# Optimization experiments

Hardware: AMD Instinct MI355X
Metric: run time of the kernel (lower is better)

## Reference

```python
"""Two layers of a hybrid autoregressive decoder trunk.

Layer i uses token mixer (i mod 2): layer 0 is a causal multi-scale pooling mixer
(PoolFormer style), layer 1 is MoBA block-sparse attention with learned top-k block
choice and a T5 relative-position bias. Every mixer is followed by a dense squared-ReLU
MLP. Every sub-layer is pre-RMSNorm, adaLN-modulated (shift, scale, gate) by a
per-sequence conditioning vector c, and added to the residual stream. A final RMSNorm
is applied at the end.

Inputs:  x (BATCH, SEQ, D_MODEL) float32, c (BATCH, D_MODEL) float32, plus parameters.
Output:  (BATCH, SEQ, D_MODEL).
"""
import math
import jax, jax.numpy as jnp
from jax import lax

D_MODEL = 1024
BATCH = 4
SEQ = 8192
DEPTH = 2

N_MIXERS = 2
N_POOL_LAYERS = (DEPTH + 1) // 2
N_MOBA_LAYERS = DEPTH // 2
POOL_WINDOWS = (2, 4, 8, 16)
N_POOL_GROUPS = len(POOL_WINDOWS)
POOL_GROUP = D_MODEL // N_POOL_GROUPS
HEAD_DIM = 64
N_HEADS = D_MODEL // HEAD_DIM
MOBA_BLOCK = 256
MOBA_TOPK = 3
Q_CHUNK = 128
NUM_BUCKETS = 32
MAX_DISTANCE = 1024
D_FF = 4 * D_MODEL
EPS = 1e-6


def rmsnorm(x, g):
    xf = x.astype(jnp.float32)
    y = xf * lax.rsqrt(jnp.mean(xf * xf, axis=-1, keepdims=True) + EPS)
    return (y * g.astype(jnp.float32)).astype(x.dtype)


def modulate(h, shift, scale):
    return h * (1 + scale[:, None, :]) + shift[:, None, :]


def t5_bucket(dist):
    """Causal (unidirectional) T5 bucket of a non-negative int32 distance."""
    max_exact = NUM_BUCKETS // 2
    nf = jnp.maximum(dist, 1).astype(jnp.float32)
    large = max_exact + (jnp.log(nf / max_exact) / math.log(MAX_DISTANCE / max_exact)
                         * (NUM_BUCKETS - max_exact)).astype(jnp.int32)
    large = jnp.minimum(large, NUM_BUCKETS - 1)
    return jnp.where(dist < max_exact, dist, large)


def pool_mixer(h, w_pool, pool_scale):
    """Causal multi-scale pooling: per channel group g, trailing mean over POOL_WINDOWS[g]
    positions (count excludes positions before the sequence start) minus the token,
    then a per-group linear map and a per-channel scale."""
    B, S, D = h.shape
    hf = h.astype(jnp.float32)
    cs = jnp.concatenate([jnp.zeros((B, 1, D), jnp.float32), jnp.cumsum(hf, axis=1)], axis=1)
    t = jnp.arange(S)
    groups = []
    for g, w in enumerate(POOL_WINDOWS):
        sl = slice(g * POOL_GROUP, (g + 1) * POOL_GROUP)
        cs_g = cs[:, :, sl]
        lo = jnp.maximum(t + 1 - w, 0)
        win_sum = cs_g[:, 1:] - jnp.take(cs_g, lo, axis=1)
        cnt = jnp.minimum(t + 1, w).astype(jnp.float32)[None, :, None]
        groups.append(win_sum / cnt - hf[:, :, sl])
    pooled = jnp.stack(groups, axis=2)
    y = jnp.einsum('bsgi,gio->bsgo', pooled, w_pool.astype(jnp.float32)).reshape(B, S, D)
    return (y * pool_scale.astype(jnp.float32)).astype(h.dtype)


def moba_attention(h, w_qkv, w_o, rel_bias):
    """MoBA: per head, each query scores every fully-past key block by q . mean(k_block),
    keeps the top min(3, #past blocks) plus its own block (causal inside), and attends
    over the gathered blocks' keys/values with a T5 relative-position bias."""
    B, S, D = h.shape
    H, Dh, BL = N_HEADS, HEAD_DIM, MOBA_BLOCK
    qkv = h @ w_qkv
    q, k, v = jnp.split(qkv, 3, axis=-1)
    q = q.reshape(B, S, H, Dh).transpose(0, 2, 1, 3)
    k = k.reshape(B, S, H, Dh).transpose(0, 2, 1, 3)
    v = v.reshape(B, S, H, Dh).transpose(0, 2, 1, 3)
    nb = -(-S // BL)
    pad = nb * BL - S
    kb = jnp.pad(k, ((0, 0), (0, 0), (0, pad), (0, 0))).reshape(B, H, nb, BL, Dh)
    vb = jnp.pad(v, ((0, 0), (0, 0), (0, pad), (0, 0))).reshape(B, H, nb, BL, Dh)
    kmean = jnp.mean(kb.astype(jnp.float32), axis=3)
    top = min(MOBA_TOPK, nb - 1)
    scale = HEAD_DIM ** -0.5
    rb = rel_bias.astype(jnp.float32)
    rbT = rb.T
    bi = jnp.arange(B)[:, None, None]
    hi = jnp.arange(H)[None, :, None]
    hi4 = jnp.arange(H)[None, :, None, None]
    n_chunks = S // Q_CHUNK

    def chunk_fn(ci):
        s0 = ci * Q_CHUNK
        qf = lax.dynamic_slice_in_dim(q, s0, Q_CHUNK, axis=2).astype(jnp.float32)
        tq = s0 + jnp.arange(Q_CHUNK)
        own = s0 // BL
        k_own = lax.dynamic_index_in_dim(kb, own, axis=2, keepdims=False)
        v_own = lax.dynamic_index_in_dim(vb, own, axis=2, keepdims=False)
        dist_own = tq[:, None] - (own * BL + jnp.arange(BL))[None, :]
        bias_own = rb[t5_bucket(jnp.maximum(dist_own, 0))].transpose(2, 0, 1)[None]
        logit_own = jnp.einsum('bhqd,bhkd->bhqk', qf, k_own.astype(jnp.float32)) * scale + bias_own
        logit_own = jnp.where((dist_own >= 0)[None, None], logit_own, -jnp.inf)
        logits = []
        sel = []
        if top > 0:
            gate = jnp.einsum('bhqd,bhnd->bhqn', qf, kmean)
            past = jnp.arange(nb) < own
            gate = jnp.where(past[None, None, None], gate, -jnp.inf)
            _, idx = lax.top_k(gate, top)
            for r in range(top):
                idx_r = idx[..., r]
                k_sel = kb[bi, hi, idx_r]
                kpos = idx_r[..., None] * BL + jnp.arange(BL)
                dist = tq[None, None, :, None] - kpos
                bias_r = rbT[hi4, t5_bucket(jnp.maximum(dist, 0))]
                lg = jnp.einsum('bhqd,bhqkd->bhqk', qf, k_sel.astype(jnp.float32)) * scale + bias_r
                lg = jnp.where((idx_r < own)[..., None], lg, -jnp.inf)
                logits.append(lg)
                sel.append(idx_r)
        logits.append(logit_own)
        p = jax.nn.softmax(jnp.concatenate(logits, axis=-1), axis=-1)
        out = jnp.einsum('bhqk,bhkd->bhqd', p[..., top * BL:], v_own.astype(jnp.float32))
        for r in range(top):
            v_sel = vb[bi, hi, sel[r]]
            out = out + jnp.einsum('bhqk,bhqkd->bhqd', p[..., r * BL:(r + 1) * BL],
                                   v_sel.astype(jnp.float32))
        return out.astype(h.dtype)

    o = lax.map(chunk_fn, jnp.arange(n_chunks))
    o = o.transpose(1, 0, 3, 2, 4).reshape(B, S, D)
    return o @ w_o


def squared_relu_mlp(h, w_up, w_down):
    a = jax.nn.relu(h @ w_up)
    return (a * a) @ w_down


def setup_inputs(seed: int = 0) -> dict:
    key = jax.random.key(seed)
    ks = jax.random.split(key, 16)
    f32 = jnp.float32
    D = D_MODEL
    nrm = lambda k, shape, s: jax.random.normal(k, shape, f32) * s
    return {
        "x": nrm(ks[0], (BATCH, SEQ, D), 1.0),
        "c": nrm(ks[1], (BATCH, D), 1.0),
        "rel_bias": nrm(ks[2], (NUM_BUCKETS, N_HEADS), 0.5),
        "w_mod": nrm(ks[3], (DEPTH, D, 6 * D), 0.5 * D ** -0.5),
        "b_mod": nrm(ks[4], (DEPTH, 6 * D), 0.02),
        "norm_mix": 1.0 + nrm(ks[5], (DEPTH, D), 0.02),
        "norm_mlp": 1.0 + nrm(ks[6], (DEPTH, D), 0.02),
        "w_pool": nrm(ks[7], (N_POOL_LAYERS, N_POOL_GROUPS, POOL_GROUP, POOL_GROUP), POOL_GROUP ** -0.5),
        "pool_scale": 1.0 + nrm(ks[8], (N_POOL_LAYERS, D), 0.05),
        "w_qkv": nrm(ks[9], (N_MOBA_LAYERS, D, 3 * D), D ** -0.5),
        "w_o": nrm(ks[10], (N_MOBA_LAYERS, D, D), D ** -0.5),
        "w_up": nrm(ks[11], (DEPTH, D, D_FF), D ** -0.5),
        "w_down": nrm(ks[12], (DEPTH, D_FF, D), D_FF ** -0.5),
        "norm_final": 1.0 + nrm(ks[13], (D,), 0.02),
    }


def reference(x, c, rel_bias, w_mod, b_mod, norm_mix, norm_mlp, w_pool, pool_scale,
              w_qkv, w_o, w_up, w_down, norm_final):
    c_act = jax.nn.silu(c)
    for i in range(DEPTH):
        mod = c_act @ w_mod[i] + b_mod[i]
        sh1, sc1, g1, sh2, sc2, g2 = jnp.split(mod, 6, axis=-1)
        h = modulate(rmsnorm(x, norm_mix[i]), sh1, sc1)
        if i % N_MIXERS == 0:
            y = pool_mixer(h, w_pool[i // N_MIXERS], pool_scale[i // N_MIXERS])
        else:
            y = moba_attention(h, w_qkv[i // N_MIXERS], w_o[i // N_MIXERS], rel_bias)
        x = x + g1[:, None, :] * y
        h = modulate(rmsnorm(x, norm_mlp[i]), sh2, sc2)
        x = x + g2[:, None, :] * squared_relu_mlp(h, w_up[i], w_down[i])
    return rmsnorm(x, norm_final)
```

## Files before the change

### kernel.hip

```cpp
#include <hip/hip_runtime.h>
#include <utility>
#include <cstdio>
#include <cstdint>

__device__ __forceinline__ float shx(float v, int m, int lane) { return __builtin_bit_cast(float, __builtin_amdgcn_ds_bpermute((lane ^ m) << 2, __builtin_bit_cast(int, v))); }
__device__ __forceinline__ unsigned shup(unsigned v, int o, int lane) { return (unsigned)__builtin_amdgcn_ds_bpermute(((lane - o) & 63) << 2, (int)v); }
__device__ __forceinline__ size_t hm_off(size_t row, int b, int h) { return (row + (size_t)(15 * b + h) * 8192) * 64; }
__device__ __forceinline__ int lane_id() { unsigned z = 0u; asm volatile("" : "+s"(z)); return (int)__builtin_amdgcn_mbcnt_hi(~0u, __builtin_amdgcn_mbcnt_lo(~0u, z)); }

namespace pg8 {
#define PG8_LAS __attribute__((address_space(3)))
#define PG8_GAS __attribute__((address_space(1)))
typedef unsigned short bf16_t;
typedef short bf16x8 __attribute__((ext_vector_type(8)));
typedef float f32x4 __attribute__((ext_vector_type(4)));
typedef unsigned u32x4 __attribute__((ext_vector_type(4)));
constexpr int BM = 256, BK = 64, HALF = 128, HTB = HALF * BK * 2, STAGE_BYTES = 8 * HTB, NXCD = 8, WGM = 8;

__host__ __device__ __forceinline__ int lds_byte(int r, int c) { const int st = (r >> 4) * 2 + (c >> 5), rr = r & 15, cc = c & 31, ob = rr * 64 + cc * 2; return st * 1024 + (ob ^ (((ob >> 9) & 1) << 5)); }
__host__ __device__ __forceinline__ void stage_rc(int b, int& R, int& C) { const int st = b / 1024, sb = b % 1024, swz = sb ^ (((sb >> 9) & 1) << 5); R = (st >> 1) * 16 + swz / 64; C = (st & 1) * 32 + (swz % 64) / 2; }
__host__ __device__ __forceinline__ int perm32(int rho) { const int n = rho >> 4, i = rho & 15; return 8 * (i >> 2) + 4 * n + (i & 3); }

struct Unit { int pm, pn; };
struct Gemm { const PG8_GAS bf16_t* A; const PG8_GAS bf16_t* Bt; int M, N, K, lda, a_pn_off, a_tileb; };

struct StaticOrder {
    int nM, nN, nwg, G, c;
    __host__ __device__ void init(int M, int N, int G_, int c_) { nM = M / BM; nN = N / BM; nwg = nM * nN; G = G_; c = c_; }
    __host__ __device__ bool next(int i, Unit& u) const {
        const long L = (long)i * G + c; if (L >= nwg) return false;
        int wgid = (int)L; { const int q = nwg / NXCD, r = nwg % NXCD, xcd = wgid % NXCD, off = wgid / NXCD; wgid = (xcd < r ? xcd * (q + 1) : r * (q + 1) + (xcd - r) * q) + off; }
        const int nig = WGM * nN, gid = wgid / nig, fm = gid * WGM, gsz = (nM - fm) < WGM ? (nM - fm) : WGM;
        u.pm = fm + ((wgid % nig) % gsz); u.pn = (wgid % nig) / gsz; return true;
    }
};

__device__ __forceinline__ unsigned cvt_pk_bf16(float lo, float hi) { unsigned r; asm volatile("v_cvt_pk_bf16_f32 %0, %1, %2" : "=v"(r) : "v"(lo), "v"(hi)); return r; }

constexpr int SEQ_ = 8192;
constexpr float EPS_ = 1e-6f;
constexpr float C2_ = 0.125f * 1.4426950408889634f;


__device__ __forceinline__ float row_rstd(const PG8_GAS float* SS, int row, int fq, int fr) {
    const f32x4 s4 = *(const PG8_GAS f32x4*)(SS + (size_t)row * 16 + 4 * fq);
    float s = (s4[0] + s4[1]) + (s4[2] + s4[3]);
    const int ln = fq * 16 + fr; s += shx(s, 16, ln); s += shx(s, 32, ln);
    return rsqrtf(s * (1.0f / 1024.0f) + EPS_);
}

constexpr int RSTD_TAB_OFF = 132096;
__device__ __forceinline__ void fill_rstd_tab(PG8_LAS unsigned char* ldsbase, int par, const PG8_GAS float* SS, int pm, int wid, int lane) {
    if (lane < 32) { const int r = wid * 32 + lane; const PG8_GAS f32x4* p = (const PG8_GAS f32x4*)(SS + (size_t)(pm * BM + r) * 16);
        const f32x4 a = p[0], b = p[1], c = p[2], d = p[3];
        const float g0 = (a[0] + a[1]) + (a[2] + a[3]), g1 = (b[0] + b[1]) + (b[2] + b[3]), g2 = (c[0] + c[1]) + (c[2] + c[3]), g3 = (d[0] + d[1]) + (d[2] + d[3]);
        ((PG8_LAS float*)(ldsbase + RSTD_TAB_OFF + par * 1024))[r] = rsqrtf(((g0 + g1) + (g2 + g3)) * (1.0f / 1024.0f) + EPS_); }
}
__device__ __forceinline__ f32x4 bf_lo4(const u32x4& w) { return (f32x4){__builtin_bit_cast(float, w.x << 16), __builtin_bit_cast(float, w.x & 0xffff0000u), __builtin_bit_cast(float, w.y << 16), __builtin_bit_cast(float, w.y & 0xffff0000u)}; }
__device__ __forceinline__ f32x4 bf_hi4(const u32x4& w) { return (f32x4){__builtin_bit_cast(float, w.z << 16), __builtin_bit_cast(float, w.z & 0xffff0000u), __builtin_bit_cast(float, w.w << 16), __builtin_bit_cast(float, w.w & 0xffff0000u)}; }
struct EpiRes {
    static constexpr bool PERM = true, NEEDS_RSTD = false;
    const PG8_GAS bf16_t* Rb; PG8_GAS bf16_t* Xb; const PG8_GAS float* gate; const PG8_GAS float* cscale; const PG8_GAS float* gnext; const PG8_GAS float* scn; PG8_GAS bf16_t* XN; PG8_GAS float* SS;
    __device__ __forceinline__ void operator()(f32x4 (&acc)[2][2][4][2], const Unit& u, int wr, int wc, int fr, int fq) const {
        const int b = u.pm >> 5, colb = u.pn * BM + wc * 32 + 8 * fq, row0 = u.pm * BM + wr * 64 + fr;
        float ssq[2][4];
#pragma unroll
        for (int bj = 0; bj < 2; ++bj) {
            f32x4 gt[2], cs[2];
#pragma unroll
            for (int n = 0; n < 2; ++n) { const int col = colb + bj * HALF + 4 * n;
                f32x4 gv = *(const PG8_GAS f32x4*)(gate + b * 6144 + col); if (cscale) gv = gv * *(const PG8_GAS f32x4*)(cscale + col); gt[n] = gv;
                const f32x4 sc = *(const PG8_GAS f32x4*)(scn + b * 6144 + col); cs[n] = *(const PG8_GAS f32x4*)(gnext + col) * (sc + 1.0f); }
#pragma unroll
            for (int ai = 0; ai < 2; ++ai)
#pragma unroll
                for (int m = 0; m < 4; ++m) { const size_t off = ((size_t)(u.pm * 4 + u.pn) * 256 + (wr * 64 + fr + ai * HALF + m * 16)) * 256 + (wc * 32 + 8 * fq + bj * HALF);
                    const u32x4 rw = *(const PG8_GAS u32x4*)(Rb + off); const f32x4 r0 = bf_lo4(rw), r1 = bf_hi4(rw);
                    const f32x4 y0 = r0 + gt[0] * acc[ai][bj][m][0], y1 = r1 + gt[1] * acc[ai][bj][m][1];
                    u32x4 xw; xw.x = cvt_pk_bf16(y0[0], y0[1]); xw.y = cvt_pk_bf16(y0[2], y0[3]); xw.z = cvt_pk_bf16(y1[0], y1[1]); xw.w = cvt_pk_bf16(y1[2], y1[3]);
                    *(PG8_GAS u32x4*)(Xb + off) = xw;
                    const f32x4 x0 = bf_lo4(xw), x1 = bf_hi4(xw);
                    const float q = (x0[0] * x0[0] + x0[1] * x0[1]) + (x0[2] * x0[2] + x0[3] * x0[3]) + (x1[0] * x1[0] + x1[1] * x1[1]) + (x1[2] * x1[2] + x1[3] * x1[3]);
                    ssq[ai][m] = (bj == 0) ? q : ssq[ai][m] + q;
                    const f32x4 a0 = x0 * cs[0], a1 = x1 * cs[1]; u32x4 w; w.x = cvt_pk_bf16(a0[0], a0[1]); w.y = cvt_pk_bf16(a0[2], a0[3]); w.z = cvt_pk_bf16(a1[0], a1[1]); w.w = cvt_pk_bf16(a1[2], a1[3]);
                    *(PG8_GAS u32x4*)(XN + off) = w;
                }
        }
#pragma unroll
        for (int ai = 0; ai < 2; ++ai)
#pragma unroll
            for (int m = 0; m < 4; ++m) { float q = ssq[ai][m]; q += shx(q, 16, fq * 16 + fr); q += shx(q, 32, fq * 16 + fr); if (fq == 0) SS[(size_t)(row0 + ai * HALF + m * 16) * 16 + u.pn * 4 + wc] = q; }
    }
};

struct EpiFinal {
    static constexpr bool PERM = true, NEEDS_RSTD = false;
    const PG8_GAS bf16_t* R; PG8_GAS float* OUT; const PG8_GAS float* gate; const PG8_GAS float* gfin; PG8_GAS float* SS; PG8_GAS unsigned* cnt;
    __device__ __forceinline__ void operator()(f32x4 (&acc)[2][2][4][2], const Unit& u, int wr, int wc, int fr_, int fq_) const {
        int fr = fr_, fq = fq_; asm volatile("" : "+v"(fr), "+v"(fq));
        const int b = u.pm >> 5, colb = u.pn * BM + wc * 32 + 8 * fq, row0 = u.pm * BM + wr * 64 + fr, ln = fq * 16 + fr;
        float ssq[2][4];
#pragma unroll
        for (int bj = 0; bj < 2; ++bj) {
            const f32x4 gt0 = *(const PG8_GAS f32x4*)(gate + b * 6144 + colb + bj * HALF), gt1 = *(const PG8_GAS f32x4*)(gate + b * 6144 + colb + bj * HALF + 4);
#pragma unroll
            for (int ai = 0; ai < 2; ++ai)
#pragma unroll
                for (int m = 0; m < 4; ++m) { const size_t off = (size_t)(row0 + ai * HALF + m * 16) * 1024 + colb + bj * HALF;
                    const u32x4 rw = *(const PG8_GAS u32x4*)(R + ((size_t)(u.pm * 4 + u.pn) * 256 + (wr * 64 + fr + ai * HALF + m * 16)) * 256 + (wc * 32 + 8 * fq + bj * HALF));
                    const f32x4 x0 = bf_lo4(rw) + gt0 * acc[ai][bj][m][0], x1 = bf_hi4(rw) + gt1 * acc[ai][bj][m][1];
                    acc[ai][bj][m][0] = x0; acc[ai][bj][m][1] = x1;
                    const float q = (x0[0] * x0[0] + x0[1] * x0[1]) + (x0[2] * x0[2] + x0[3] * x0[3]) + (x1[0] * x1[0] + x1[1] * x1[1]) + (x1[2] * x1[2] + x1[3] * x1[3]);
                    ssq[ai][m] = (bj == 0) ? q : ssq[ai][m] + q;
                    asm volatile("" : "+v"(acc[ai][bj][m][0]), "+v"(acc[ai][bj][m][1]), "+v"(ssq[ai][m]));
                    if (m & 1) asm volatile("" ::: "memory"); }
        }
#pragma unroll
        for (int ai = 0; ai < 2; ++ai)
#pragma unroll
            for (int m = 0; m < 4; ++m) { float q = ssq[ai][m]; q += shx(q, 16, ln); q += shx(q, 32, ln);
                if (fq == 0) __hip_atomic_store(SS + (size_t)(row0 + ai * HALF + m * 16) * 16 + u.pn * 4 + wc, q, __ATOMIC_RELAXED, __HIP_MEMORY_SCOPE_AGENT); }
        asm volatile("s_waitcnt vmcnt(0)" ::: "memory");
        PG8_GAS unsigned* c = cnt + 64 * u.pm;
        if (ln == 0) (void)__hip_atomic_fetch_add(c, 1u, __ATOMIC_RELAXED, __HIP_MEMORY_SCOPE_AGENT);
        for (unsigned sp = 0; sp < (1u << 22); ++sp) { if ((unsigned)__builtin_amdgcn_readfirstlane((int)__hip_atomic_load(c, __ATOMIC_RELAXED, __HIP_MEMORY_SCOPE_AGENT)) >= 32u) break; __builtin_amdgcn_s_sleep(2); }
        int row1 = row0, colc = colb; asm volatile("" : "+v"(row1), "+v"(colc));
        float rs[2][4];
#pragma unroll
        for (int ai = 0; ai < 2; ++ai)
#pragma unroll
            for (int m = 0; m < 4; ++m) { const PG8_GAS float* sp4 = SS + (size_t)(row1 + ai * HALF + m * 16) * 16 + 4 * fq;
                float t = (__hip_atomic_load(sp4, __ATOMIC_RELAXED, __HIP_MEMORY_SCOPE_AGENT) + __hip_atomic_load(sp4 + 1, __ATOMIC_RELAXED, __HIP_MEMORY_SCOPE_AGENT))
                        + (__hip_atomic_load(sp4 + 2, __ATOMIC_RELAXED, __HIP_MEMORY_SCOPE_AGENT) + __hip_atomic_load(sp4 + 3, __ATOMIC_RELAXED, __HIP_MEMORY_SCOPE_AGENT));
                t += shx(t, 16, ln); t += shx(t, 32, ln); rs[ai][m] = rsqrtf(t * (1.0f / 1024.0f) + EPS_); }
#pragma unroll
        for (int bj = 0; bj < 2; ++bj) {
            const f32x4 g0 = *(const PG8_GAS f32x4*)(gfin + colc + bj * HALF), g1 = *(const PG8_GAS f32x4*)(gfin + colc + bj * HALF + 4);
#pragma unroll
// ... 58 lines not shown
            if (t == 1) {
#pragma unroll
                for (int o = 1; o < 16; o <<= 1) {
#pragma unroll
                    for (int j = 0; j < 4; ++j) { cs0[j] += shx(cs0[j], o, fq * 16 + fr); cs1[j] += shx(cs1[j], o, fq * 16 + fr); } }
                if (fr == 0) { PG8_GAS float* kp = KMP + ((size_t)u.pm * 2 + wr) * 1024 + colt + bj * HALF; *(f32x4*)kp = cs0; *(PG8_GAS f32x4*)(kp + 4) = cs1; }
            }
        }
    }
};

template <class Epi, class Sched, bool ALIGN_EPI>
__device__ __forceinline__ void gemm_phase(PG8_LAS unsigned char* lds, const Gemm g, const Sched& S, const Epi& E_, int wave_id) {
    Epi E = E_;
    int tid = wave_id * 64 + lane_id(); asm volatile("" : "+v"(tid));
    const int wid = __builtin_amdgcn_readfirstlane(tid >> 6), lane = tid & 63, wr = wid >> 2, wc = wid & 3, fr = lane & 15, fq = lane >> 4;
    const int K = g.K, nt = K / BK, lda = g.lda;
    unsigned voffA[2], voffB[2];
#pragma unroll
    for (int i = 0; i < 2; ++i) { int R, C; stage_rc(tid * 16 + i * 8192, R, C); const int Rb = Epi::PERM ? ((R & ~31) + perm32(R & 31)) : R;
        voffA[i] = (unsigned)(R * lda + C) * 2u; voffB[i] = (unsigned)(Rb * K + C) * 2u; }
    const size_t kstep = (size_t)(BK * 2);
    const size_t hstepA = (size_t)HALF * lda * 2, tstepA = (g.a_tileb == 512) ? 2 * hstepA : (size_t)(K / 256) * g.a_tileb, hstepB = (size_t)HALF * K * 2, tstepB = 2 * hstepB;
    const size_t tileb = (size_t)g.a_tileb;
#define PG8_KOFF(t) ((size_t)((t) >> 2) * tileb + (size_t)((t) & 3) * 128)
    const unsigned ldsw = (unsigned)wid * 1024u;
    const int aoff = lds_byte(wr * 64 + fr, fq * 8), boff = lds_byte(wc * 32 + fr, fq * 8);
#define PG8_SA(b, h) (((b) * 2 + (h)) * HTB)
#define PG8_SB(b, h) ((4 + (b) * 2 + (h)) * HTB)
#define PG8_STAGE(bufoff, gbase, voff) do { _Pragma("unroll") for (int _i = 0; _i < 2; ++_i) \
        __builtin_amdgcn_global_load_lds((const PG8_GAS unsigned*)((const PG8_GAS char*)(gbase) + (voff)[_i]), (PG8_LAS unsigned*)(lds + (bufoff) + ldsw + _i * 8192), 16, 0, 0); } while (0)
#define PG8_LDA(dst, b, h) do { _Pragma("unroll") for (int m = 0; m < 4; ++m) _Pragma("unroll") for (int k = 0; k < 2; ++k) dst[m][k] = *(const PG8_LAS bf16x8*)(lds + PG8_SA(b, h) + aoff + m * 2048 + k * 1024); } while (0)
#define PG8_LDB(dst, b, h) do { _Pragma("unroll") for (int n = 0; n < 2; ++n) _Pragma("unroll") for (int k = 0; k < 2; ++k) dst[n][k] = *(const PG8_LAS bf16x8*)(lds + PG8_SB(b, h) + boff + n * 2048 + k * 1024); } while (0)
#define PG8_MMA(ai, bj, At, Bt) do { __builtin_amdgcn_s_setprio(1); _Pragma("unroll") for (int m = 0; m < 4; ++m) _Pragma("unroll") for (int n = 0; n < 2; ++n) _Pragma("unroll") for (int k = 0; k < 2; ++k) \
        acc[ai][bj][m][n] = __builtin_amdgcn_mfma_f32_16x16x32_bf16(Bt[n][k], At[m][k], acc[ai][bj][m][n], 0, 0, 0); __builtin_amdgcn_s_setprio(0); } while (0)
#define PG8_WAIT_V(n) asm volatile("s_waitcnt vmcnt(" #n ")" ::: "memory")
#define PG8_WAIT_L(n) asm volatile("s_waitcnt lgkmcnt(" #n ")" ::: "memory")
#define PG8_BAR __builtin_amdgcn_s_barrier()
#define PG8_SCHED __builtin_amdgcn_sched_barrier(0)
    Unit cur, nxt; int ui = 0;
    if (!S.next(0, cur)) return;
    int rpar = 0;
    if constexpr (Epi::NEEDS_RSTD) { fill_rstd_tab(lds, 0, E.SS, cur.pm, wid, lane); E.par = 0; }
    f32x4 acc[2][2][4][2];
#pragma unroll
    for (int a = 0; a < 2; ++a)
#pragma unroll
        for (int b = 0; b < 2; ++b)
#pragma unroll
            for (int m = 0; m < 4; ++m)
#pragma unroll
                for (int n = 0; n < 2; ++n) acc[a][b][m][n] = (f32x4){0.f, 0.f, 0.f, 0.f};
    bf16x8 At[4][2], B0[2][2], B1[2][2];
    const PG8_GAS char* cA = (const PG8_GAS char*)g.A + (size_t)cur.pm * tstepA + (size_t)cur.pn * g.a_pn_off * 2; const PG8_GAS char* cB = (const PG8_GAS char*)g.Bt + (size_t)cur.pn * tstepB;
    PG8_STAGE(PG8_SB(0, 0), cB, voffB); PG8_STAGE(PG8_SB(0, 1), cB + hstepB, voffB); PG8_STAGE(PG8_SA(0, 0), cA, voffA); PG8_STAGE(PG8_SA(0, 1), cA + hstepA, voffA);
    if (wr == 1) PG8_BAR;
    PG8_WAIT_V(2); PG8_BAR;
    PG8_STAGE(PG8_SB(1, 0), cB + kstep, voffB); PG8_STAGE(PG8_SA(1, 0), cA + kstep, voffA); PG8_STAGE(PG8_SB(1, 1), cB + hstepB + kstep, voffB);
    PG8_WAIT_V(6); PG8_BAR;
    for (;;) {
        const bool has_next = S.next(ui + 1, nxt);
        const PG8_GAS char* nA = has_next ? (const PG8_GAS char*)g.A + (size_t)nxt.pm * tstepA + (size_t)nxt.pn * g.a_pn_off * 2 : cA; const PG8_GAS char* nB = has_next ? (const PG8_GAS char*)g.Bt + (size_t)nxt.pn * tstepB : cB;
        for (int t = 0; t < nt; t += 2) {
            const bool last = (t == nt - 2);
            const PG8_GAS char* a1 = cA + PG8_KOFF(t + 1);
            const PG8_GAS char* a2 = last ? nA : cA + PG8_KOFF(t + 2); const PG8_GAS char* b2 = last ? nB : cB + (size_t)(t + 2) * kstep;
            const PG8_GAS char* a3 = a2 + kstep; const PG8_GAS char* b3 = b2 + kstep;
            PG8_LDB(B0, 0, 0); PG8_LDB(B1, 0, 1); PG8_SCHED; PG8_LDA(At, 0, 0); PG8_STAGE(PG8_SA(1, 1), a1 + hstepA, voffA);
            PG8_WAIT_V(8); PG8_WAIT_L(0); PG8_BAR; PG8_MMA(0, 0, At, B0); PG8_MMA(0, 1, At, B1); PG8_BAR; PG8_SCHED;
            PG8_LDA(At, 0, 1); PG8_STAGE(PG8_SB(0, 0), b2, voffB); PG8_STAGE(PG8_SB(0, 1), b2 + hstepB, voffB); PG8_STAGE(PG8_SA(0, 0), a2, voffA);
            PG8_WAIT_V(8); PG8_WAIT_L(0); PG8_BAR; PG8_MMA(1, 0, At, B0); PG8_MMA(1, 1, At, B1); PG8_BAR; PG8_SCHED;
            PG8_LDB(B0, 1, 0); PG8_LDB(B1, 1, 1); PG8_SCHED; PG8_LDA(At, 1, 0); PG8_STAGE(PG8_SA(0, 1), a2 + hstepA, voffA);
            PG8_WAIT_V(8); PG8_WAIT_L(0); PG8_BAR; PG8_MMA(0, 0, At, B0); PG8_MMA(0, 1, At, B1); PG8_BAR; PG8_SCHED;
            PG8_LDA(At, 1, 1); PG8_STAGE(PG8_SB(1, 0), b3, voffB); PG8_STAGE(PG8_SB(1, 1), b3 + hstepB, voffB); PG8_STAGE(PG8_SA(1, 0), a3, voffA);
            PG8_WAIT_V(8); PG8_WAIT_L(0); PG8_BAR; PG8_MMA(1, 0, At, B0); PG8_MMA(1, 1, At, B1); PG8_BAR; PG8_SCHED;
        }
        if constexpr (ALIGN_EPI) { if (wr == 0) PG8_BAR; }
        if constexpr (Epi::NEEDS_RSTD) E.par = rpar;
        E(acc, cur, wr, wc, fr, fq);
        if constexpr (Epi::NEEDS_RSTD) { if (has_next && nxt.pm != cur.pm) { rpar ^= 1; fill_rstd_tab(lds, rpar, E.SS, nxt.pm, wid, lane); } }
        if (!has_next) break;
#pragma unroll
        for (int a = 0; a < 2; ++a)
#pragma unroll
            for (int b = 0; b < 2; ++b)
#pragma unroll
                for (int m = 0; m < 4; ++m)
#pragma unroll
                    for (int n = 0; n < 2; ++n) acc[a][b][m][n] = (f32x4){0.f, 0.f, 0.f, 0.f};
        cur = nxt; cA = nA; cB = nB; ++ui;
        if constexpr (ALIGN_EPI) { if (wr == 1) PG8_BAR; }
    }
    PG8_WAIT_V(0);
    if constexpr (!ALIGN_EPI) { if (wr == 0) PG8_BAR; }
    PG8_BAR;
#undef PG8_KOFF
#undef PG8_SA
#undef PG8_SB
#undef PG8_STAGE
#undef PG8_LDA
#undef PG8_LDB
#undef PG8_MMA
#undef PG8_WAIT_V
#undef PG8_WAIT_L
#undef PG8_BAR
#undef PG8_SCHED
}
}

constexpr int NWAVES = 8;
constexpr int BATCH = 4, SEQ = 8192, D = 1024, NH = 16, HD = 64, FF = 4096, M = BATCH * SEQ, NQKV = 3 * D, NBLK = 32, BLK = 256;
constexpr float EPS = 1e-6f;
constexpr float LOG2E = 1.4426950408889634f;

constexpr size_t MiB = 1u << 20;
constexpr size_t WS_CTL = 0, CTL_ZERO_BYTES = 1 * MiB;
constexpr size_t WS_MOD = 1 * MiB;
constexpr size_t WS_BIAS_UP0 = WS_MOD + 256 * 1024;
constexpr size_t WS_BIAS_QKV = WS_BIAS_UP0 + 64 * 1024;
constexpr size_t WS_BIAS_UP1 = WS_BIAS_QKV + 64 * 1024;
constexpr size_t WS_KMP = 2 * MiB;
constexpr size_t WS_SS = 3 * MiB;
constexpr size_t WS_WPOOL = 6 * MiB, WS_WQKV = 8 * MiB, WS_WO = 14 * MiB, WS_WUP0 = 16 * MiB, WS_WUP1 = 24 * MiB, WS_WDN0 = 32 * MiB, WS_WDN1 = 40 * MiB;
constexpr size_t WS_XNA = 48 * MiB, WS_XNB = 112 * MiB;
constexpr size_t WS_HB = 176 * MiB;
constexpr size_t WS_Q = 176 * MiB, WS_K = 240 * MiB, WS_V = 304 * MiB;
constexpr size_t WS_PL = 496 * MiB;
constexpr size_t WS_CNT = 503 * MiB;
constexpr size_t WS_KBM = 503 * MiB + 512 * 1024;
constexpr size_t WS_POB = 48 * MiB;
constexpr size_t WS_SEG = 368 * MiB;
constexpr size_t WS_XR = 432 * MiB;
constexpr size_t WS_O = 368 * MiB;
constexpr size_t WS_DUMP = 504 * MiB;
constexpr size_t WS_END = 506 * MiB;
constexpr int CW_BAR = 4096;
constexpr int CW_FIN = 24576;
constexpr int CW_TOT = 16384;

constexpr int RING_OFF = 0, RING_BYTES = 131072;
constexpr int LDSCTL_OFF = RING_BYTES, MISC_OFF = LDSCTL_OFF + 320;
constexpr int LDS_BYTES = 151552;

#define GAS __attribute__((address_space(1)))
#define LAS __attribute__((address_space(3)))
typedef unsigned short bf16;
typedef unsigned v4u __attribute__((ext_vector_type(4)));
typedef unsigned v2u __attribute__((ext_vector_type(2)));
typedef float f32x4 __attribute__((ext_vector_type(4)));
typedef GAS unsigned gu32;
#define RLX_AGENT __ATOMIC_RELAXED, __HIP_MEMORY_SCOPE_AGENT
#define LDS_WAIT() asm volatile("s_waitcnt lgkmcnt(0)" ::: "memory")
__device__ __forceinline__ unsigned f2bf(float f) { unsigned u = __builtin_bit_cast(unsigned, f); return (u + 0x7fffu + ((u >> 16) & 1u)) >> 16; }
__device__ __forceinline__ unsigned pk2(float lo, float hi) { return f2bf(lo) | (f2bf(hi) << 16); }
__device__ __forceinline__ float bf2f(unsigned short v) { return __builtin_bit_cast(float, (unsigned)v << 16); }

#define XB_TMO      128
#define XB_XCNT(j)  (256  + 64 * (j))
#define XB_XSUB(j)  (1280 + 64 * (j))
#define XB_XGEN(j)  (2304 + 64 * (j))
#define XB_TOP      3328
#define XB_TOPGEN   3392
#define XCD_BAR_WORDS 3456
#define XB_SPIN_CAP (1u << 18)
__device__ __forceinline__ unsigned xb_ld(GAS unsigned* p)              { return __hip_atomic_load(p, __ATOMIC_RELAXED, __HIP_MEMORY_SCOPE_AGENT); }
__device__ __forceinline__ unsigned xb_add(GAS unsigned* p, unsigned v) { return __hip_atomic_fetch_add(p, v, __ATOMIC_RELAXED, __HIP_MEMORY_SCOPE_AGENT); }
__device__ __forceinline__ unsigned xb_xcc_id() { return (unsigned)__builtin_amdgcn_s_getreg((3 << 11) | 20) & 0xFu; }
#define XB_SPIN(cond, bar) do { unsigned _sp = 0; while (cond) { __builtin_amdgcn_s_sleep(1); \
    if ((++_sp & 255u) == 0u) { if (xb_ld(&(bar)[XB_TMO])) break; if (_sp > XB_SPIN_CAP) { (void)xb_add(&(bar)[XB_TMO], 1u); break; } } } } while (0)
struct XcdBarrier { GAS unsigned* bar; unsigned x; volatile LAS unsigned* st; int wave; };
__device__ __forceinline__ XcdBarrier xcd_barrier_post(GAS unsigned* bar, volatile LAS unsigned* st) {
    XcdBarrier b; b.bar = bar; b.x = xb_xcc_id(); b.st = st;
    if (threadIdx.x == 0) (void)xb_add(&bar[XB_XCNT(b.x)], 1u);
    return b;
}
__device__ __forceinline__ void xcd_barrier_complete(GAS unsigned* bar, unsigned x, unsigned& nloc, unsigned& nx) {
    const unsigned G = gridDim.x * gridDim.y * gridDim.z;
// ... 71 lines not shown
__device__ __forceinline__ void p0_prologue(Frame& F) {
    if (F.vcu < 192) {
        LAS float* cact = (LAS float*)(F.lds + 67584);
        LAS float* red = (LAS float*)(F.lds + 67584 + 16384);
        const int l = F.vcu / 96, j0 = (F.vcu % 96) * 64;
        for (int i = F.tid; i < 4096; i += NWAVES * 64) { const float v = F.c[i]; cact[i] = v / (1.f + __expf(-v)); }
        __syncthreads();
        const int sub = F.lane >> 4, c4 = F.lane & 15;
        f32x4 a0 = {0.f, 0.f, 0.f, 0.f}, a1 = a0, a2 = a0, a3 = a0;
        const GAS float* wb = F.w_mod + (size_t)l * 1024 * 6144 + j0 + 4 * c4;
#pragma unroll 4
        for (int it = 0; it < 32; ++it) { const int k = 32 * it + 4 * F.wave + sub; const f32x4 wv = *(const GAS f32x4*)(wb + (size_t)k * 6144);
            a0 += wv * cact[k]; a1 += wv * cact[1024 + k]; a2 += wv * cact[2048 + k]; a3 += wv * cact[3072 + k]; }
#pragma unroll
        for (int j = 0; j < 4; ++j) { a0[j] += __shfl_xor(a0[j], 16); a0[j] += __shfl_xor(a0[j], 32); a1[j] += __shfl_xor(a1[j], 16); a1[j] += __shfl_xor(a1[j], 32);
            a2[j] += __shfl_xor(a2[j], 16); a2[j] += __shfl_xor(a2[j], 32); a3[j] += __shfl_xor(a3[j], 16); a3[j] += __shfl_xor(a3[j], 32); }
        if (sub == 0) { LAS f32x4* r4 = (LAS f32x4*)(red + F.wave * 256); r4[0 * 16 + c4] = a0; r4[1 * 16 + c4] = a1; r4[2 * 16 + c4] = a2; r4[3 * 16 + c4] = a3; }
        __syncthreads();
        if (F.tid < 256) { const int b = F.tid >> 6, col = F.tid & 63; float s = 0.f;
#pragma unroll
            for (int w = 0; w < 8; ++w) s += red[w * 256 + b * 64 + col];
            ((GAS float*)(F.ws + WS_MOD))[(l * 4 + b) * 6144 + j0 + col] = s + F.b_mod[l * 6144 + j0 + col]; }
    }
    LAS float* scr = (LAS float*)(F.lds + RING_OFF + F.wave * 8448);
    const int gw = F.vcu * NWAVES + F.wave, NGW = F.G * NWAVES;
    constexpr int I_POOL = 4 * 32, I_QKV = 16 * 96, I_O = 16 * 32, I_UP = 16 * 128, I_DN = 64 * 32;
    constexpr int NITEMS = I_POOL + I_QKV + I_O + 2 * I_UP + 2 * I_DN;
    auto desc = [&](int it) -> TItem {
        int r = it;
        if (r < I_POOL) { const int g = r / 32; return TItem{F.w_pool + (size_t)g * 65536, (GAS bf16*)(F.ws + WS_WPOOL), 256, 256, g * 256, r % 32}; } r -= I_POOL;
        if (r < I_QKV) return TItem{F.w_qkv, (GAS bf16*)(F.ws + WS_WQKV), D, NQKV, 0, r}; r -= I_QKV;
        if (r < I_O) return TItem{F.w_o, (GAS bf16*)(F.ws + WS_WO), D, D, 0, r}; r -= I_O;
        if (r < 2 * I_UP) { const int l = r / I_UP; return TItem{F.w_up + (size_t)l * D * FF, (GAS bf16*)(F.ws + (l ? WS_WUP1 : WS_WUP0)), D, FF, 0, r % I_UP}; } r -= 2 * I_UP;
        const int l = r / I_DN; return TItem{F.w_down + (size_t)l * FF * D, (GAS bf16*)(F.ws + (l ? WS_WDN1 : WS_WDN0)), FF, D, 0, r % I_DN};
    };
    f32x4 ta[8], tb[8];
    int it = gw;
    if (it < NITEMS) { TItem cur = desc(it); tload(cur, ta, F.lane);
        for (;;) {
            const int itn = it + NGW; const bool hn = itn < NITEMS; TItem nxt = cur;
            if (hn) { nxt = desc(itn); tload(nxt, tb, F.lane); }
            tstore(cur, ta, scr, F.lane);
            if (!hn) break;
#pragma unroll
            for (int i = 0; i < 8; ++i) ta[i] = tb[i];
            cur = nxt; it = itn;
        } }
}

__device__ __forceinline__ void p1_bias(Frame& F) {
    const int gw = F.vcu * NWAVES + F.wave, NGW = F.G * NWAVES;
    const GAS float* MOD = (const GAS float*)(F.ws + WS_MOD);
    for (int it = gw; it < 4096 + 3072 + 4096; it += NGW) {
        const GAS bf16* wt; const GAS float* sh; GAS float* dst; int n, N;
        if (it < 4096) { n = it; N = 4096; wt = (const GAS bf16*)(F.ws + WS_WUP0); sh = MOD + 3072; dst = (GAS float*)(F.ws + WS_BIAS_UP0); }
        else if (it < 4096 + 3072) { n = it - 4096; N = 3072; wt = (const GAS bf16*)(F.ws + WS_WQKV); sh = MOD + 4 * 6144; dst = (GAS float*)(F.ws + WS_BIAS_QKV); }
        else { n = it - 7168; N = 4096; wt = (const GAS bf16*)(F.ws + WS_WUP1); sh = MOD + 4 * 6144 + 3072; dst = (GAS float*)(F.ws + WS_BIAS_UP1); }
        const v4u w0 = *(const GAS v4u*)(wt + (size_t)n * 1024 + F.lane * 16), w1 = *(const GAS v4u*)(wt + (size_t)n * 1024 + F.lane * 16 + 8);
        float wf[16];
#pragma unroll
        for (int j = 0; j < 4; ++j) { wf[2 * j] = __builtin_bit_cast(float, w0[j] << 16); wf[2 * j + 1] = __builtin_bit_cast(float, w0[j] & 0xffff0000u);
            wf[8 + 2 * j] = __builtin_bit_cast(float, w1[j] << 16); wf[8 + 2 * j + 1] = __builtin_bit_cast(float, w1[j] & 0xffff0000u); }
#pragma unroll
        for (int b = 0; b < 4; ++b) { const GAS f32x4* sp = (const GAS f32x4*)(sh + b * 6144 + F.lane * 16); float s = 0.f;
#pragma unroll
            for (int j = 0; j < 4; ++j) { const f32x4 sv = sp[j]; s += wf[4 * j] * sv[0] + wf[4 * j + 1] * sv[1] + wf[4 * j + 2] * sv[2] + wf[4 * j + 3] * sv[3]; }
            s = wave_sum(s); if (F.lane == 0) dst[b * N + n] = s; }
    }
}
__device__ __forceinline__ void p1_pool(Frame& F) {
    LAS float* ring = (LAS float*)(F.lds + RING_OFF);
    const GAS float* MOD = (const GAS float*)(F.ws + WS_MOD); GAS bf16* XN = (GAS bf16*)(F.ws + WS_XNA); GAS bf16* XR = (GAS bf16*)(F.ws + WS_XR);
    for (int run = F.vcu; run < M / 128; run += F.G) {
        const int t0 = run * 128, s0 = t0 % SEQ, b = t0 / SEQ;
        f32x4 gam[4];
#pragma unroll
        for (int j = 0; j < 4; ++j) gam[j] = *(const GAS f32x4*)(F.norm_mix + 4 * (F.lane + 64 * j));
        const int c4 = F.tid & 255, rh = F.tid >> 8, gi = c4 >> 6, w = 2 << gi;
        const f32x4 sc1 = *(const GAS f32x4*)(MOD + b * 6144 + 1024 + 4 * c4) + 1.0f;
        f32x4 v[2][4];
        const GAS float* xb = F.x + (size_t)b * SEQ * D + 4 * F.lane;
        int st = (s0 > 0 ? -1 : 0);
#pragma unroll
        for (int rr = 0; rr < 2; ++rr)
#pragma unroll
            for (int j = 0; j < 4; ++j) v[rr][j] = *(const GAS f32x4*)(xb + (size_t)(s0 + 16 * st + 2 * F.wave + rr) * D + 256 * j);
        for (; st < 8; ++st) {
            if (st >= 0) {
#pragma unroll
                for (int rr = 0; rr < 2; ++rr)
#pragma unroll
                    for (int j = 0; j < 4; ++j) { v2u o2; o2.x = pk2(v[rr][j][0], v[rr][j][1]); o2.y = pk2(v[rr][j][2], v[rr][j][3]);
                        { const size_t trow = (size_t)b * SEQ + s0 + 16 * st + 2 * F.wave + rr; *(GAS v2u*)(XR + (((trow >> 8) * 4 + j) * 256 + (trow & 255)) * 256 + 4 * F.lane) = o2; } } }
            float ss0 = 0.f, ss1 = 0.f;
#pragma unroll
            for (int j = 0; j < 4; ++j) { ss0 += (v[0][j][0] * v[0][j][0] + v[0][j][1] * v[0][j][1]) + (v[0][j][2] * v[0][j][2] + v[0][j][3] * v[0][j][3]);
                ss1 += (v[1][j][0] * v[1][j][0] + v[1][j][1] * v[1][j][1]) + (v[1][j][2] * v[1][j][2] + v[1][j][3] * v[1][j][3]); }
#pragma unroll
            for (int o = 1; o < 64; o <<= 1) { ss0 += __shfl_xor(ss0, o); ss1 += __shfl_xor(ss1, o); }
            const float rs0 = rsqrtf(ss0 * (1.0f / D) + EPS), rs1 = rsqrtf(ss1 * (1.0f / D) + EPS);
            { const int sr = s0 + 16 * st + 2 * F.wave;
#pragma unroll
              for (int j = 0; j < 4; ++j) { *(LAS f32x4*)(ring + (sr & 31) * 1024 + 4 * (F.lane + 64 * j)) = v[0][j] * rs0 * gam[j]; *(LAS f32x4*)(ring + ((sr + 1) & 31) * 1024 + 4 * (F.lane + 64 * j)) = v[1][j] * rs1 * gam[j]; } }
            if (st + 1 < 8) {
#pragma unroll
                for (int rr = 0; rr < 2; ++rr)
#pragma unroll
                    for (int j = 0; j < 4; ++j) v[rr][j] = *(const GAS f32x4*)(xb + (size_t)(s0 + 16 * (st + 1) + 2 * F.wave + rr) * D + 256 * j); }
            __syncthreads();
            if (st >= 0) {
                const int sA = s0 + 16 * st + 8 * rh;
                f32x4 sum = {0.f, 0.f, 0.f, 0.f};
                { const int cnt0 = (sA < w) ? sA : w; for (int i = 1; i <= cnt0; ++i) sum += *(const LAS f32x4*)(ring + ((sA - i) & 31) * 1024 + 4 * c4); }
#pragma unroll
                for (int r = 0; r < 8; ++r) { const int s = sA + r; const f32x4 cur = *(const LAS f32x4*)(ring + (s & 31) * 1024 + 4 * c4);
                    sum += cur; if (s >= w) sum -= *(const LAS f32x4*)(ring + ((s - w) & 31) * 1024 + 4 * c4);
                    const float inv = 1.0f / (float)((s + 1 < w) ? s + 1 : w);
                    const f32x4 p = (sum * inv - cur) * sc1;
                    v2u o; o.x = pk2(p[0], p[1]); o.y = pk2(p[2], p[3]);
                    *(GAS v2u*)(XN + ((size_t)b * SEQ + s) * D + 4 * c4) = o; }
// ... 464 lines not shown
    }
    asm volatile("s_waitcnt vmcnt(0)" ::: "memory");
    __syncthreads();
}
}

__device__ __forceinline__ void final_norm(Frame& Fr) {
    struct { int lane, vcu, wave, G; const GAS float* norm_final; GAS float* out; } F{Fr.wave * 64 + lane_id(), Fr.vcu, Fr.wave, Fr.G, Fr.norm_final, Fr.out};
    asm volatile("" : "+v"(F.lane)); F.lane &= 63;
    const int gw = F.vcu * NWAVES + F.wave, NGW = F.G * NWAVES;
    f32x4 gam[4];
#pragma unroll
    for (int j = 0; j < 4; ++j) gam[j] = *(const GAS f32x4*)(F.norm_final + 4 * (F.lane + 64 * j));
    for (int row = gw; row < M; row += NGW) { GAS float* xr = F.out + (size_t)row * D; f32x4 v[4]; float ss = 0.f;
#pragma unroll
        for (int j = 0; j < 4; ++j) { v[j] = *(const GAS f32x4*)(xr + 4 * (F.lane + 64 * j)); ss += (v[j][0] * v[j][0] + v[j][1] * v[j][1]) + (v[j][2] * v[j][2] + v[j][3] * v[j][3]); }
#pragma unroll
        for (int o = 1; o < 64; o <<= 1) ss += shx(ss, o, F.lane);
        const float rstd = rsqrtf(ss * (1.0f / D) + EPS);
#pragma unroll
        for (int j = 0; j < 4; ++j) *(GAS f32x4*)(xr + 4 * (F.lane + 64 * j)) = v[j] * rstd * gam[j]; }
}

__global__ void __launch_bounds__(NWAVES * 64, 2) fwd_megakernel(Args args) {
    __shared__ __attribute__((aligned(16))) unsigned char lds[LDS_BYTES];
    Frame F;
    F.lds = (LAS unsigned char*)lds;
    F.tid = threadIdx.x; F.lane = F.tid & 63; F.wave = __builtin_amdgcn_readfirstlane(F.tid >> 6);
    F.G = gridDim.x; { const int bx = blockIdx.x; F.vcu = (F.G % 8 == 0) ? (bx % 8) * (F.G / 8) + bx / 8 : bx; }
    F.x = args.in[0]; F.c = args.in[1]; F.rel_bias = args.in[2]; F.w_mod = args.in[3]; F.b_mod = args.in[4]; F.norm_mix = args.in[5]; F.norm_mlp = args.in[6];
    F.w_pool = args.in[7]; F.pool_scale = args.in[8]; F.w_qkv = args.in[9]; F.w_o = args.in[10]; F.w_up = args.in[11]; F.w_down = args.in[12]; F.norm_final = args.in[13];
    F.out = args.out; F.ws = args.ws;
    volatile LAS unsigned* MISC = (volatile LAS unsigned*)(F.lds + MISC_OFF);
    for (int u = F.tid; u < (LDS_BYTES - LDSCTL_OFF) / 4; u += NWAVES * 64) ((LAS unsigned*)(F.lds + LDSCTL_OFF))[u] = 0u;
    __syncthreads();
    gu32* ctl = (gu32*)(F.ws + WS_CTL);
    XcdBarrier bar = xcd_barrier_post((GAS unsigned*)(ctl + CW_BAR), MISC + 8); bar.wave = F.wave;
    GAS unsigned char* ws = F.ws;
#define WSB(off) ((GAS bf16*)(ws + (off)))
#define WSF(off) ((GAS float*)(ws + (off)))

    p0_prologue(F);
    xcd_barrier(bar);
    p1_bias(F); p1_pool(F);
    xcd_barrier(bar);

    for (int ph = 0; ph < 10; ++ph) {
        asm volatile("" : "+s"(ws));
        const GAS float* MOD = WSF(WS_MOD); GAS float* SS = WSF(WS_SS);
        const int kind = (ph == 0 || ph == 2 || ph == 7) ? 0 : (ph == 1 || ph == 8) ? 1 : (ph == 3) ? 2 : (ph == 4) ? 3 : (ph == 5) ? 4 : (ph == 6) ? 5 : 7;
        if (kind == 0) {
            pg8::Gemm g; pg8::EpiRes E;
            if (ph == 0) { g = pg8::Gemm{WSB(WS_XNA), WSB(WS_WPOOL), M, D, 256, D, 256, 512};
                E = pg8::EpiRes{WSB(WS_XR), WSB(WS_XR), MOD + 2048, F.pool_scale, F.norm_mlp, MOD + 4096, WSB(WS_XNB), SS}; }
            else if (ph == 2) { g = pg8::Gemm{WSB(WS_HB), WSB(WS_WDN0), M, D, FF, 256, 0, 131072};
                E = pg8::EpiRes{WSB(WS_XR), WSB(WS_XR), MOD + 5120, nullptr, F.norm_mix + D, MOD + 4 * 6144 + 1024, WSB(WS_XNA), SS}; }
            else { g = pg8::Gemm{WSB(WS_O), WSB(WS_WO), M, D, D, D, 0, 512};
                E = pg8::EpiRes{WSB(WS_XR), WSB(WS_XR), MOD + 4 * 6144 + 2048, nullptr, F.norm_mlp + D, MOD + 4 * 6144 + 4096, WSB(WS_XNB), SS}; }
            pg8::StaticOrder S; S.init(M, D, F.G, (int)blockIdx.x);
            pg8::gemm_phase<pg8::EpiRes, pg8::StaticOrder, true>(F.lds + RING_OFF, g, S, E, F.wave);
        } else if (kind == 1) {
            const pg8::Gemm g{WSB(WS_XNB), WSB(ph == 1 ? WS_WUP0 : WS_WUP1), M, FF, D, 256, 0, 131072};
            const pg8::EpiUp E{SS, WSF(ph == 1 ? WS_BIAS_UP0 : WS_BIAS_UP1), WSB(WS_HB), FF, F.lds, 0};
            pg8::StaticOrder S; S.init(M, FF, F.G, (int)blockIdx.x);
            pg8::gemm_phase<pg8::EpiUp, pg8::StaticOrder, true>(F.lds + RING_OFF, g, S, E, F.wave);
        } else if (kind == 2) {
            const pg8::Gemm g{WSB(WS_XNA), WSB(WS_WQKV), M, NQKV, D, 256, 0, 131072};
            const pg8::EpiQKV E{SS, WSF(WS_BIAS_QKV), WSB(WS_Q), (size_t)(WS_K - WS_Q) / 2, WSF(WS_KMP), F.lds, 0};
            pg8::StaticOrder S; S.init(M, NQKV, F.G, (int)blockIdx.x);
            pg8::gemm_phase<pg8::EpiQKV, pg8::StaticOrder, true>(F.lds + RING_OFF, g, S, E, F.wave);
        } else if (kind == 3) { F.ws = ws; att::route(F);
        } else if (kind == 4) { F.ws = ws; att::gather(F);
        } else if (kind == 5) { F.ws = ws; att::own_block(F);
        } else {
            const pg8::Gemm g{WSB(WS_HB), WSB(WS_WDN1), M, D, FF, 256, 0, 131072};
            const pg8::EpiFinal E{WSB(WS_XR), F.out, MOD + 4 * 6144 + 5120, F.norm_final, SS, (GAS unsigned*)(ws + WS_CTL) + CW_FIN};
            pg8::StaticOrder S; S.init(M, D, F.G, (int)blockIdx.x);
            pg8::gemm_phase<pg8::EpiFinal, pg8::StaticOrder, true>(F.lds + RING_OFF, g, S, E, F.wave);
            break;
        }
        xcd_barrier(bar);
    }
}

extern "C" void kernel_launch(void* const* d_in, const int* in_sizes, int n_in, void* d_out, int out_size, void* d_ws, size_t ws_size, hipStream_t stream) {
    static int grid = 0;
    if (grid == 0) {
        if (n_in != 14 || in_sizes[0] != M * D || out_size != M * D || ws_size < WS_END) { fprintf(stderr, "kernel_launch: unexpected shapes / workspace (n_in %d, in0 %d, out %d, ws %zu)\n", n_in, n_in > 0 ? in_sizes[0] : -1, out_size, ws_size); grid = -1; return; }
        int dev = 0, cus = 0, per_cu = 0;
        if (hipGetDevice(&dev) != hipSuccess || hipDeviceGetAttribute(&cus, hipDeviceAttributeMultiprocessorCount, dev) != hipSuccess) { grid = -1; return; }
        if (hipOccupancyMaxActiveBlocksPerMultiprocessor(&per_cu, (const void*)fwd_megakernel, NWAVES * 64, 0) != hipSuccess || per_cu < 1) { fprintf(stderr, "kernel_launch: occupancy query says %d blocks per CU\n", per_cu); }
        (void)hipGetLastError();
        grid = cus;
    }
    if (grid < 0) return;
    if (hipMemsetAsync((char*)d_ws + WS_CTL, 0, CTL_ZERO_BYTES, stream) != hipSuccess) return;
    Args a{};
    for (int i = 0; i < 14; ++i) a.in[i] = (const GAS float*)d_in[i];
    a.out = (GAS float*)d_out; a.ws = (GAS unsigned char*)d_ws;
    hipLaunchKernelGGL(fwd_megakernel, dim3(grid), dim3(NWAVES * 64), 0, stream, a);
}
```

Before: 1.754 ms.

## Fold adaLN scale and norm gain into per-batch GEMM weights, drop XN writes

The per-channel modulation factor gamma*(1+scale) is folded into per-batch copies of the up-projection and QKV weights, built in the bias prologue. The GEMMs then read the raw residual stream XR instead of a separately written normalized activation, and the residual epilogue no longer computes or stores XN. This removes a full bf16 activation write per residual epilogue in exchange for four times larger weight copies, a per-batch B stride in the GEMM, and extra prologue work. The QKV weight copies are staged in unused space of the output buffer, and scaling before the bf16 rounding of the weights slightly changes numerics.

```diff
diff --git a/kernel.hip b/kernel.hip
--- a/kernel.hip
+++ b/kernel.hip
@@ -22,7 +22,7 @@
 __host__ __device__ __forceinline__ int perm32(int rho) { const int n = rho >> 4, i = rho & 15; return 8 * (i >> 2) + 4 * n + (i & 3); }
 
 struct Unit { int pm, pn; };
-struct Gemm { const PG8_GAS bf16_t* A; const PG8_GAS bf16_t* Bt; int M, N, K, lda, a_pn_off, a_tileb; };
+struct Gemm { const PG8_GAS bf16_t* A; const PG8_GAS bf16_t* Bt; int M, N, K, lda, a_pn_off, a_tileb; size_t b_bstride = 0; };
 
 struct StaticOrder {
     int nM, nN, nwg, G, c;
@@ -60,17 +60,16 @@
 __device__ __forceinline__ f32x4 bf_hi4(const u32x4& w) { return (f32x4){__builtin_bit_cast(float, w.z << 16), __builtin_bit_cast(float, w.z & 0xffff0000u), __builtin_bit_cast(float, w.w << 16), __builtin_bit_cast(float, w.w & 0xffff0000u)}; }
 struct EpiRes {
     static constexpr bool PERM = true, NEEDS_RSTD = false;
-    const PG8_GAS bf16_t* Rb; PG8_GAS bf16_t* Xb; const PG8_GAS float* gate; const PG8_GAS float* cscale; const PG8_GAS float* gnext; const PG8_GAS float* scn; PG8_GAS bf16_t* XN; PG8_GAS float* SS;
+    const PG8_GAS bf16_t* Rb; PG8_GAS bf16_t* Xb; const PG8_GAS float* gate; const PG8_GAS float* cscale; PG8_GAS float* SS;
     __device__ __forceinline__ void operator()(f32x4 (&acc)[2][2][4][2], const Unit& u, int wr, int wc, int fr, int fq) const {
         const int b = u.pm >> 5, colb = u.pn * BM + wc * 32 + 8 * fq, row0 = u.pm * BM + wr * 64 + fr;
         float ssq[2][4];
 #pragma unroll
         for (int bj = 0; bj < 2; ++bj) {
-            f32x4 gt[2], cs[2];
+            f32x4 gt[2];
 #pragma unroll
             for (int n = 0; n < 2; ++n) { const int col = colb + bj * HALF + 4 * n;
-                f32x4 gv = *(const PG8_GAS f32x4*)(gate + b * 6144 + col); if (cscale) gv = gv * *(const PG8_GAS f32x4*)(cscale + col); gt[n] = gv;
-                const f32x4 sc = *(const PG8_GAS f32x4*)(scn + b * 6144 + col); cs[n] = *(const PG8_GAS f32x4*)(gnext + col) * (sc + 1.0f); }
+                f32x4 gv = *(const PG8_GAS f32x4*)(gate + b * 6144 + col); if (cscale) gv = gv * *(const PG8_GAS f32x4*)(cscale + col); gt[n] = gv; }
 #pragma unroll
             for (int ai = 0; ai < 2; ++ai)
 #pragma unroll
@@ -82,8 +81,6 @@
                     const f32x4 x0 = bf_lo4(xw), x1 = bf_hi4(xw);
                     const float q = (x0[0] * x0[0] + x0[1] * x0[1]) + (x0[2] * x0[2] + x0[3] * x0[3]) + (x1[0] * x1[0] + x1[1] * x1[1]) + (x1[2] * x1[2] + x1[3] * x1[3]);
                     ssq[ai][m] = (bj == 0) ? q : ssq[ai][m] + q;
-                    const f32x4 a0 = x0 * cs[0], a1 = x1 * cs[1]; u32x4 w; w.x = cvt_pk_bf16(a0[0], a0[1]); w.y = cvt_pk_bf16(a0[2], a0[3]); w.z = cvt_pk_bf16(a1[0], a1[1]); w.w = cvt_pk_bf16(a1[2], a1[3]);
-                    *(PG8_GAS u32x4*)(XN + off) = w;
                 }
         }
 #pragma unroll
@@ -248,7 +245,7 @@
 #pragma unroll
                 for (int n = 0; n < 2; ++n) acc[a][b][m][n] = (f32x4){0.f, 0.f, 0.f, 0.f};
     bf16x8 At[4][2], B0[2][2], B1[2][2];
-    const PG8_GAS char* cA = (const PG8_GAS char*)g.A + (size_t)cur.pm * tstepA + (size_t)cur.pn * g.a_pn_off * 2; const PG8_GAS char* cB = (const PG8_GAS char*)g.Bt + (size_t)cur.pn * tstepB;
+    const PG8_GAS char* cA = (const PG8_GAS char*)g.A + (size_t)cur.pm * tstepA + (size_t)cur.pn * g.a_pn_off * 2; const PG8_GAS char* cB = (const PG8_GAS char*)g.Bt + (size_t)cur.pn * tstepB + (size_t)(cur.pm >> 5) * g.b_bstride;
     PG8_STAGE(PG8_SB(0, 0), cB, voffB); PG8_STAGE(PG8_SB(0, 1), cB + hstepB, voffB); PG8_STAGE(PG8_SA(0, 0), cA, voffA); PG8_STAGE(PG8_SA(0, 1), cA + hstepA, voffA);
     if (wr == 1) PG8_BAR;
     PG8_WAIT_V(2); PG8_BAR;
@@ -256,7 +253,7 @@
     PG8_WAIT_V(6); PG8_BAR;
     for (;;) {
         const bool has_next = S.next(ui + 1, nxt);
-        const PG8_GAS char* nA = has_next ? (const PG8_GAS char*)g.A + (size_t)nxt.pm * tstepA + (size_t)nxt.pn * g.a_pn_off * 2 : cA; const PG8_GAS char* nB = has_next ? (const PG8_GAS char*)g.Bt + (size_t)nxt.pn * tstepB : cB;
+        const PG8_GAS char* nA = has_next ? (const PG8_GAS char*)g.A + (size_t)nxt.pm * tstepA + (size_t)nxt.pn * g.a_pn_off * 2 : cA; const PG8_GAS char* nB = has_next ? (const PG8_GAS char*)g.Bt + (size_t)nxt.pn * tstepB + (size_t)(nxt.pm >> 5) * g.b_bstride : cB;
         for (int t = 0; t < nt; t += 2) {
             const bool last = (t == nt - 2);
             const PG8_GAS char* a1 = cA + PG8_KOFF(t + 1);
@@ -319,6 +316,8 @@
 constexpr size_t WS_SS = 3 * MiB;
 constexpr size_t WS_WPOOL = 6 * MiB, WS_WQKV = 8 * MiB, WS_WO = 14 * MiB, WS_WUP0 = 16 * MiB, WS_WUP1 = 24 * MiB, WS_WDN0 = 32 * MiB, WS_WDN1 = 40 * MiB;
 constexpr size_t WS_XNA = 48 * MiB, WS_XNB = 112 * MiB;
+constexpr size_t WS_WSUP0 = 112 * MiB, WS_WSUP1 = 144 * MiB;
+constexpr size_t OUT_WSQKV = 96 * MiB;
 constexpr size_t WS_HB = 176 * MiB;
 constexpr size_t WS_Q = 176 * MiB, WS_K = 240 * MiB, WS_V = 304 * MiB;
 constexpr size_t WS_PL = 496 * MiB;
@@ -496,10 +495,10 @@
     const int gw = F.vcu * NWAVES + F.wave, NGW = F.G * NWAVES;
     const GAS float* MOD = (const GAS float*)(F.ws + WS_MOD);
     for (int it = gw; it < 4096 + 3072 + 4096; it += NGW) {
-        const GAS bf16* wt; const GAS float* sh; GAS float* dst; int n, N;
-        if (it < 4096) { n = it; N = 4096; wt = (const GAS bf16*)(F.ws + WS_WUP0); sh = MOD + 3072; dst = (GAS float*)(F.ws + WS_BIAS_UP0); }
-        else if (it < 4096 + 3072) { n = it - 4096; N = 3072; wt = (const GAS bf16*)(F.ws + WS_WQKV); sh = MOD + 4 * 6144; dst = (GAS float*)(F.ws + WS_BIAS_QKV); }
-        else { n = it - 7168; N = 4096; wt = (const GAS bf16*)(F.ws + WS_WUP1); sh = MOD + 4 * 6144 + 3072; dst = (GAS float*)(F.ws + WS_BIAS_UP1); }
+        const GAS bf16* wt; const GAS float* sh; GAS float* dst; int n, N; GAS bf16* wsc; const GAS float* gam;
+        if (it < 4096) { n = it; N = 4096; wt = (const GAS bf16*)(F.ws + WS_WUP0); sh = MOD + 3072; dst = (GAS float*)(F.ws + WS_BIAS_UP0); wsc = (GAS bf16*)(F.ws + WS_WSUP0); gam = F.norm_mlp; }
+        else if (it < 4096 + 3072) { n = it - 4096; N = 3072; wt = (const GAS bf16*)(F.ws + WS_WQKV); sh = MOD + 4 * 6144; dst = (GAS float*)(F.ws + WS_BIAS_QKV); wsc = (GAS bf16*)((GAS unsigned char*)F.out + OUT_WSQKV); gam = F.norm_mix + D; }
+        else { n = it - 7168; N = 4096; wt = (const GAS bf16*)(F.ws + WS_WUP1); sh = MOD + 4 * 6144 + 3072; dst = (GAS float*)(F.ws + WS_BIAS_UP1); wsc = (GAS bf16*)(F.ws + WS_WSUP1); gam = F.norm_mlp + D; }
         const v4u w0 = *(const GAS v4u*)(wt + (size_t)n * 1024 + F.lane * 16), w1 = *(const GAS v4u*)(wt + (size_t)n * 1024 + F.lane * 16 + 8);
         float wf[16];
 #pragma unroll
@@ -509,7 +508,12 @@
         for (int b = 0; b < 4; ++b) { const GAS f32x4* sp = (const GAS f32x4*)(sh + b * 6144 + F.lane * 16); float s = 0.f;
 #pragma unroll
             for (int j = 0; j < 4; ++j) { const f32x4 sv = sp[j]; s += wf[4 * j] * sv[0] + wf[4 * j + 1] * sv[1] + wf[4 * j + 2] * sv[2] + wf[4 * j + 3] * sv[3]; }
-            s = wave_sum(s); if (F.lane == 0) dst[b * N + n] = s; }
+            s = wave_sum(s); if (F.lane == 0) dst[b * N + n] = s;
+            const GAS f32x4* cp = (const GAS f32x4*)(sh + 1024 + b * 6144 + F.lane * 16); const GAS f32x4* gp = (const GAS f32x4*)(gam + F.lane * 16); unsigned pk[8];
+#pragma unroll
+            for (int j = 0; j < 4; ++j) { const f32x4 sv = cp[j], gv = gp[j];
+                pk[2 * j] = pg8::cvt_pk_bf16(wf[4 * j] * (gv[0] * (1.0f + sv[0])), wf[4 * j + 1] * (gv[1] * (1.0f + sv[1]))); pk[2 * j + 1] = pg8::cvt_pk_bf16(wf[4 * j + 2] * (gv[2] * (1.0f + sv[2])), wf[4 * j + 3] * (gv[3] * (1.0f + sv[3]))); }
+            GAS v4u* wp = (GAS v4u*)(wsc + ((size_t)b * N + n) * 1024 + F.lane * 16); wp[0] = (v4u){pk[0], pk[1], pk[2], pk[3]}; wp[1] = (v4u){pk[4], pk[5], pk[6], pk[7]}; }
     }
 }
 __device__ __forceinline__ void p1_pool(Frame& F) {
@@ -1080,20 +1084,20 @@
         if (kind == 0) {
             pg8::Gemm g; pg8::EpiRes E;
             if (ph == 0) { g = pg8::Gemm{WSB(WS_XNA), WSB(WS_WPOOL), M, D, 256, D, 256, 512};
-                E = pg8::EpiRes{WSB(WS_XR), WSB(WS_XR), MOD + 2048, F.pool_scale, F.norm_mlp, MOD + 4096, WSB(WS_XNB), SS}; }
+                E = pg8::EpiRes{WSB(WS_XR), WSB(WS_XR), MOD + 2048, F.pool_scale, SS}; }
             else if (ph == 2) { g = pg8::Gemm{WSB(WS_HB), WSB(WS_WDN0), M, D, FF, 256, 0, 131072};
-                E = pg8::EpiRes{WSB(WS_XR), WSB(WS_XR), MOD + 5120, nullptr, F.norm_mix + D, MOD + 4 * 6144 + 1024, WSB(WS_XNA), SS}; }
+                E = pg8::EpiRes{WSB(WS_XR), WSB(WS_XR), MOD + 5120, nullptr, SS}; }
             else { g = pg8::Gemm{WSB(WS_O), WSB(WS_WO), M, D, D, D, 0, 512};
-                E = pg8::EpiRes{WSB(WS_XR), WSB(WS_XR), MOD + 4 * 6144 + 2048, nullptr, F.norm_mlp + D, MOD + 4 * 6144 + 4096, WSB(WS_XNB), SS}; }
+                E = pg8::EpiRes{WSB(WS_XR), WSB(WS_XR), MOD + 4 * 6144 + 2048, nullptr, SS}; }
             pg8::StaticOrder S; S.init(M, D, F.G, (int)blockIdx.x);
             pg8::gemm_phase<pg8::EpiRes, pg8::StaticOrder, true>(F.lds + RING_OFF, g, S, E, F.wave);
         } else if (kind == 1) {
-            const pg8::Gemm g{WSB(WS_XNB), WSB(ph == 1 ? WS_WUP0 : WS_WUP1), M, FF, D, 256, 0, 131072};
+            const pg8::Gemm g{WSB(WS_XR), WSB(ph == 1 ? WS_WSUP0 : WS_WSUP1), M, FF, D, 256, 0, 131072, (size_t)FF * D * 2};
             const pg8::EpiUp E{SS, WSF(ph == 1 ? WS_BIAS_UP0 : WS_BIAS_UP1), WSB(WS_HB), FF, F.lds, 0};
             pg8::StaticOrder S; S.init(M, FF, F.G, (int)blockIdx.x);
             pg8::gemm_phase<pg8::EpiUp, pg8::StaticOrder, true>(F.lds + RING_OFF, g, S, E, F.wave);
         } else if (kind == 2) {
-            const pg8::Gemm g{WSB(WS_XNA), WSB(WS_WQKV), M, NQKV, D, 256, 0, 131072};
+            const pg8::Gemm g{WSB(WS_XR), (const GAS bf16*)((GAS unsigned char*)F.out + OUT_WSQKV), M, NQKV, D, 256, 0, 131072, (size_t)NQKV * D * 2};
             const pg8::EpiQKV E{SS, WSF(WS_BIAS_QKV), WSB(WS_Q), (size_t)(WS_K - WS_Q) / 2, WSF(WS_KMP), F.lds, 0};
             pg8::StaticOrder S; S.init(M, NQKV, F.G, (int)blockIdx.x);
             pg8::gemm_phase<pg8::EpiQKV, pg8::StaticOrder, true>(F.lds + RING_OFF, g, S, E, F.wave);
```

New measurement: 1.747 ms. About the same (-0.4%).
